# Kernel optimization log

Hardware: AMD Instinct MI355X
Metric: run time of the kernel (lower is better)

Reference implementation:

```python
import jax
import jax.numpy as jnp
from jax import lax

D_MODEL = 1024
BATCH = 4
SEQ = 4096
DEPTH = 2

GRID_W = 64
CTX_LEN = 256
Q_BLOCK = 128
ROPE_THETA = 10000.0
NORM_EPS = 1e-6

GQA_HEADS = 8
GQA_KV_HEADS = 2
GQA_GROUP = GQA_HEADS // GQA_KV_HEADS
GQA_HEAD_DIM = 64
GQA_SCALE = GQA_HEAD_DIM ** -0.5

RWKV_HEADS = 8
RWKV_HEAD = 64
RWKV_DIM = RWKV_HEADS * RWKV_HEAD
DECAY_LORA = 64
AAA_LORA = 64
GATE_LORA = 128
LNX_EPS = 64e-5

MLA_HEADS = 8
Q_LORA = 384
KV_LORA = 256
QK_NOPE = 64
QK_ROPE = 32
V_HEAD = 64
MLA_SCALE = (QK_NOPE + QK_ROPE) ** -0.5

N_BRANCH = 3
BRANCH_W = 512
D_FF = 4 * D_MODEL

RWKV_SPLITS = (RWKV_DIM, RWKV_DIM, RWKV_DIM, 2 * DECAY_LORA, 2 * AAA_LORA, GATE_LORA)
RWKV_IN = 3 * RWKV_DIM + 2 * DECAY_LORA + 2 * AAA_LORA + GATE_LORA
SPLIT_SIZES = (GQA_HEADS * GQA_HEAD_DIM, GQA_KV_HEADS * GQA_HEAD_DIM, GQA_KV_HEADS * GQA_HEAD_DIM,
               RWKV_IN, Q_LORA, KV_LORA, QK_ROPE, N_BRANCH * D_MODEL)
N_IN = sum(SPLIT_SIZES)


def split_last(t, sizes):
    out, start = [], 0
    for s in sizes:
        out.append(t[..., start:start + s])
        start += s
    return out


def rms_norm(x, gain, eps=NORM_EPS):
    xf = x.astype(jnp.float32)
    y = xf * lax.rsqrt(jnp.mean(xf * xf, axis=-1, keepdims=True) + eps)
    return (y * gain.astype(jnp.float32)).astype(x.dtype)


def modulate(h, shift, scale):
    return h * (1.0 + scale) + shift


def rope_1d(x, pos):
    n = x.shape[-1] // 2
    inv_freq = ROPE_THETA ** (-jnp.arange(n, dtype=jnp.float32) / n)
    ang = pos.astype(jnp.float32)[:, None] * inv_freq[None, :]
    cos = jnp.cos(ang)[None, :, None, :]
    sin = jnp.sin(ang)[None, :, None, :]
    xf = x.astype(jnp.float32)
    x1, x2 = xf[..., :n], xf[..., n:]
    return jnp.concatenate([x1 * cos - x2 * sin, x1 * sin + x2 * cos], axis=-1).astype(x.dtype)


def axial_rope(x, rows, cols):
    half = x.shape[-1] // 2
    return jnp.concatenate([rope_1d(x[..., :half], rows), rope_1d(x[..., half:], cols)], axis=-1)


def block_attention(q, k, v, scale):
    b, t, hk, g, dq = q.shape
    nb = t // Q_BLOCK
    qb = jnp.moveaxis(q.reshape(b, nb, Q_BLOCK, hk, g, dq), 1, 0)

    def one_block(qi):
        s = jnp.einsum('bqhgd,bkhd->bhgqk', qi, k, preferred_element_type=jnp.float32) * scale
        p = jax.nn.softmax(s, axis=-1).astype(v.dtype)
        return jnp.einsum('bhgqk,bkhe->bqhge', p, v)

    o = lax.map(one_block, qb)
    return jnp.moveaxis(o, 0, 1).reshape(b, t, hk, g, v.shape[-1])


def gqa_branch(p_ctx, p_lat, q_gain, k_gain, pos, ctx_out):
    def heads(t, n):
        return t.reshape(t.shape[0], t.shape[1], n, GQA_HEAD_DIM)

    def keys_values(p, pos_):
        k = rms_norm(heads(p[1], GQA_KV_HEADS), k_gain)
        if pos_ is not None:
            k = axial_rope(k, *pos_)
        return k, heads(p[2], GQA_KV_HEADS)

    def queries(p, pos_):
        q = rms_norm(heads(p[0], GQA_HEADS), q_gain)
        if pos_ is not None:
            q = axial_rope(q, *pos_)
        return q.reshape(q.shape[0], q.shape[1], GQA_KV_HEADS, GQA_GROUP, GQA_HEAD_DIM)

    k_c, v_c = keys_values(p_ctx, None)
    k_l, v_l = keys_values(p_lat, pos)
    b, t = p_lat[0].shape[:2]
    y_lat = block_attention(queries(p_lat, pos), jnp.concatenate([k_c, k_l], axis=1),
                            jnp.concatenate([v_c, v_l], axis=1), GQA_SCALE).reshape(b, t, GQA_HEADS * GQA_HEAD_DIM)
    y_ctx = None
    if ctx_out:
        bc, tc = p_ctx[0].shape[:2]
        y_ctx = block_attention(queries(p_ctx, None), k_c, v_c, GQA_SCALE).reshape(bc, tc, GQA_HEADS * GQA_HEAD_DIM)
    return y_ctx, y_lat


def centred_shift(u, mu):
    zero = jnp.zeros_like(u[:, :1])
    prev = jnp.concatenate([zero, u[:, :-1]], axis=1)
    nxt = jnp.concatenate([u[:, 1:], zero], axis=1)
    return u + mu[0] * (prev - u) + mu[1] * (nxt - u)


def wkv7_scan(state0, r, decay, k, v, a_vec, b_vec, reverse, emit):
    def step(S, inp):
        r_t, w_t, k_t, v_t, a_t, b_t = inp
        sa = jnp.einsum('bhvk,bhk->bhv', S, a_t)
        S = S * w_t[:, :, None, :] + sa[..., None] * b_t[:, :, None, :] + v_t[..., None] * k_t[:, :, None, :]
        y = jnp.einsum('bhvk,bhk->bhv', S, r_t) if emit else None
        return S, y

    xs = tuple(jnp.moveaxis(t, 1, 0) for t in (r, decay, k, v, a_vec, b_vec))
    S, ys = lax.scan(step, state0, xs, reverse=reverse)
    return S, (jnp.moveaxis(ys, 0, 1) if emit else None)


def rwkv7_branch(u_ctx, u_lat, w0, w2, a0, a2, g2, k_k, k_a, r_k, ln_w, ln_b, ctx_out):
    out_dtype = u_lat.dtype
    k_a_h = k_a.reshape(RWKV_HEADS, RWKV_HEAD).astype(jnp.float32)

    def heads(t):
        return t.reshape(t.shape[0], t.shape[1], RWKV_HEADS, RWKV_HEAD)

    def prep(u):
        r, k, v, wd, ad, gd = split_last(u.astype(jnp.float32), RWKV_SPLITS)
        kk = heads(k * k_k)
        kk = kk / jnp.maximum(jnp.sqrt(jnp.sum(kk * kk, axis=-1, keepdims=True)), 1e-12)
        return heads(r), heads(k), heads(v), kk, wd, ad, gd

    def direction_inputs(k, kk, wd, ad, d):
        wd_d = wd[..., d * DECAY_LORA:(d + 1) * DECAY_LORA]
        ad_d = ad[..., d * AAA_LORA:(d + 1) * AAA_LORA]
        w_log = -jax.nn.softplus(-(w0[d] + jnp.tanh(wd_d) @ w2[d])) - 0.5
        decay = heads(jnp.exp(-jnp.exp(w_log)))
        a = heads(jax.nn.sigmoid(a0[d] + ad_d @ a2[d]))
        k_d = k * (1.0 + (a - 1.0) * k_a_h)
        return decay, k_d, -kk, kk * a

    def bonus(r, k_d, v):
        return jnp.sum(r * k_d * r_k, axis=-1, keepdims=True) * v

    def finish(y, bon, gd):
        b, t = y.shape[:2]
        mu = jnp.mean(y, axis=-1, keepdims=True)
        var = jnp.mean(jnp.square(y - mu), axis=-1, keepdims=True)
        yn = ((y - mu) * lax.rsqrt(var + LNX_EPS)).reshape(b, t, RWKV_DIM) * ln_w + ln_b
        out = (yn + bon.reshape(b, t, RWKV_DIM)) * (jax.nn.sigmoid(gd) @ g2)
        return out.astype(out_dtype)

    r_c, k_c, v_c, kk_c, wd_c, ad_c, gd_c = prep(u_ctx)
    r_l, k_l, v_l, kk_l, wd_l, ad_l, gd_l = prep(u_lat)
    state0 = jnp.zeros((u_ctx.shape[0], RWKV_HEADS, RWKV_HEAD, RWKV_HEAD), jnp.float32)
    ys_c, bs_c, ys_l, bs_l = [], [], [], []
    for d in range(2):
        rev = d == 1
        dec_c, kd_c, av_c, bv_c = direction_inputs(k_c, kk_c, wd_c, ad_c, d)
        s_ctx, y_c = wkv7_scan(state0, r_c, dec_c, kd_c, v_c, av_c, bv_c, rev, ctx_out)
        dec_l, kd_l, av_l, bv_l = direction_inputs(k_l, kk_l, wd_l, ad_l, d)
        _, y_l = wkv7_scan(s_ctx, r_l, dec_l, kd_l, v_l, av_l, bv_l, rev, True)
        ys_l.append(y_l)
        bs_l.append(bonus(r_l, kd_l, v_l))
        if ctx_out:
            ys_c.append(y_c)
            bs_c.append(bonus(r_c, kd_c, v_c))
    y_lat = finish(ys_l[0] + ys_l[1], bs_l[0] + bs_l[1], gd_l)
    y_ctx = finish(ys_c[0] + ys_c[1], bs_c[0] + bs_c[1], gd_c) if ctx_out else None
    return y_ctx, y_lat


def mla_branch(p_ctx, p_lat, q_norm, q_up, kv_norm, kv_up, pos, ctx_out):
    def keys_values(p, pos_):
        kv_down, k_rope = p[1], p[2]
        b, t = kv_down.shape[:2]
        kv = (rms_norm(kv_down, kv_norm) @ kv_up).reshape(b, t, MLA_HEADS, QK_NOPE + V_HEAD)
        k_rope = k_rope[:, :, None, :]
        if pos_ is not None:
            k_rope = axial_rope(k_rope, *pos_)
        k = jnp.concatenate([kv[..., :QK_NOPE], jnp.broadcast_to(k_rope, (b, t, MLA_HEADS, QK_ROPE))], axis=-1)
        return k, kv[..., QK_NOPE:]

    def queries(p, pos_):
        q_down = p[0]
        b, t = q_down.shape[:2]
        q = (rms_norm(q_down, q_norm) @ q_up).reshape(b, t, MLA_HEADS, QK_NOPE + QK_ROPE)
        if pos_ is not None:
            q = jnp.concatenate([q[..., :QK_NOPE], axial_rope(q[..., QK_NOPE:], *pos_)], axis=-1)
        return q[:, :, :, None, :]

    k_c, v_c = keys_values(p_ctx, None)
    k_l, v_l = keys_values(p_lat, pos)
    b, t = p_lat[0].shape[:2]
    y_lat = block_attention(queries(p_lat, pos), jnp.concatenate([k_c, k_l], axis=1),
                            jnp.concatenate([v_c, v_l], axis=1), MLA_SCALE).reshape(b, t, MLA_HEADS * V_HEAD)
    y_ctx = None
    if ctx_out:
        bc, tc = p_ctx[0].shape[:2]
        y_ctx = block_attention(queries(p_ctx, None), k_c, v_c, MLA_SCALE).reshape(bc, tc, MLA_HEADS * V_HEAD)
    return y_ctx, y_lat


def merge_branches(ys, gate_logits, w_branch, w_out):
    d = w_out.shape[0]
    gates = jax.nn.sigmoid(gate_logits)
    mixed = gates[..., :d] * (ys[0] @ w_branch[0])
    for i in range(1, N_BRANCH):
        mixed = mixed + gates[..., i * d:(i + 1) * d] * (ys[i] @ w_branch[i])
    return mixed @ w_out


def sqrelu_mlp(h, w1, w2):
    return jnp.square(jax.nn.relu(h @ w1)) @ w2


def setup_inputs(seed: int = 0) -> dict:
    key = jax.random.key(seed)
    keys = iter(jax.random.split(key, 48))
    f32 = jnp.float32
    L, D = DEPTH, D_MODEL

    def normal(shape, scale):
        return jax.random.normal(next(keys), shape, f32) * scale

    def uniform(shape, lo, hi):
        return jax.random.uniform(next(keys), shape, f32, lo, hi)

    return {
        'x': normal((BATCH, SEQ, D), 1.0),
        'c': normal((BATCH, D), 1.0),
        'ctx': normal((BATCH, CTX_LEN, D), 1.0),
        'c_ctx': normal((D,), 1.0),
        'w_mod': normal((L, D, 6 * D), 0.5 * D ** -0.5),
        'b_mod': normal((L, 6 * D), 0.02),
        'g_norm1': 1.0 + normal((L, D), 0.02),
        'g_norm2': 1.0 + normal((L, D), 0.02),
        'w_in': normal((L, D, N_IN), D ** -0.5),
        'gqa_q_gain': 1.0 + normal((L, GQA_HEAD_DIM), 0.02),
        'gqa_k_gain': 1.0 + normal((L, GQA_HEAD_DIM), 0.02),
        'rwkv_shift_mu': uniform((L, 2, RWKV_IN), 0.0, 0.5),
        'rwkv_w0': uniform((L, 2, RWKV_DIM), -6.0, -1.0),
        'rwkv_w2': normal((L, 2, DECAY_LORA, RWKV_DIM), 0.1 * DECAY_LORA ** -0.5),
        'rwkv_a0': normal((L, 2, RWKV_DIM), 0.1),
# ... rest of the reference not shown
```

## Files before the change

kernel.hip:

```cpp
#include <hip/hip_runtime.h>
#include <hip/hip_bf16.h>
#include <cstdio>
#include <cstdint>

#ifndef ONE_LAUNCH
#define ONE_LAUNCH 1
#define P2_WGS 8
#endif

constexpr int DM = 1024, NB = 4, SEQ = 4096, CTX = 256, RPB = SEQ + CTX  , MROWS = NB * RPB  , HM = 2 * RPB  ;
constexpr int NIN = 6432, PPW = 3584  , NGATE = 3072;
constexpr int C_GQ = 0, C_GK = 512, C_GV = 640, C_RW = 768, C_QD = 2688, C_KVD = 3072, C_KR = 3328, C_GATE = 3360;
constexpr int RW_R = 0, RW_K = 512, RW_V = 1024, RW_WD = 1536, RW_AD = 1664, RW_GD = 1792, RWIN = 1920;
constexpr int DFF = 4096;
constexpr float NORM_EPS = 1e-6f, LNX_EPS = 64e-5f;

__device__ __forceinline__ int otid() { int t = threadIdx.x; asm volatile("" : "+v"(t)); return t; }
namespace pg8 {
#define PG8_LAS __attribute__((address_space(3)))
typedef unsigned short bf16_t;
typedef short bf16x8 __attribute__((ext_vector_type(8)));
typedef float f32x4 __attribute__((ext_vector_type(4)));
typedef unsigned u32x4 __attribute__((ext_vector_type(4)));
constexpr int BM = 256, BK = 64, HALF = 128, HTB = HALF * BK * 2, STAGE_BYTES = 8 * HTB, NXCD = 8, WGM = 8;

__host__ __device__ __forceinline__ int lds_byte(int r, int c) { const int st = (r >> 4) * 2 + (c >> 5), rr = r & 15, cc = c & 31, ob = rr * 64 + cc * 2; return st * 1024 + (ob ^ (((ob >> 9) & 1) << 5)); }
__host__ __device__ __forceinline__ void stage_rc(int b, int& R, int& C) { const int st = b / 1024, sb = b % 1024, swz = sb ^ (((sb >> 9) & 1) << 5); R = (st >> 1) * 16 + swz / 64; C = (st & 1) * 32 + (swz % 64) / 2; }
__host__ __device__ __forceinline__ int perm32(int rho) { const int n = rho >> 4, i = rho & 15; return 8 * (i >> 2) + 4 * n + (i & 3); }

struct Unit { int pm, pn, ka; };
struct Gemm { const bf16_t* A; const bf16_t* Bt; int lda, ldb, K; };

struct TileOrder {
    int nM, nN, nwg, G, c, skipctx;
    __device__ void init(int nM_, int nN_, int G_, int c_, int skip_) { nM = nM_; nN = nN_; nwg = nM * nN; G = G_; c = c_; skipctx = skip_; }
    __device__ bool next(int i, Unit& u) const {
        const long L = (long)i * G + c; if (L >= nwg) return false;
        int wgid = (int)L; { const int q = nwg / NXCD, r = nwg % NXCD, xcd = wgid % NXCD, off = wgid / NXCD; wgid = (xcd < r ? xcd * (q + 1) : r * (q + 1) + (xcd - r) * q) + off; }
        const int nig = WGM * nN, gid = wgid / nig, fm = gid * WGM, gsz = (nM - fm) < WGM ? (nM - fm) : WGM;
        u.pm = fm + ((wgid % nig) % gsz); u.pn = (wgid % nig) / gsz; u.ka = 0;
        if (skipctx) u.pm = u.pm + u.pm / 16 + 1;
        return true;
    }
    __device__ __forceinline__ void a_ready(const Unit&) const {}
    __device__ __forceinline__ void done(const Unit&) const {}
};

struct CtxSplitOrder {
    int G, c, kslice;
    __device__ void init(int G_, int c_, int kslice_) { G = G_; c = c_; kslice = kslice_; }
    __device__ bool next(int i, Unit& u) const { const int L = i * G + c; if (L >= 64) return false; const int t = L >> 2; u.pm = (t >> 2) * 17; u.pn = t & 3; u.ka = (L & 3) * kslice; return true; }
    __device__ __forceinline__ void a_ready(const Unit&) const {}
    __device__ __forceinline__ void done(const Unit&) const {}
};
__device__ __forceinline__ unsigned cvt_pk_bf16(float lo, float hi) { unsigned r; asm volatile("v_cvt_pk_bf16_f32 %0, %1, %2" : "=v"(r) : "v"(lo), "v"(hi)); return r; }
__device__ __forceinline__ float bf_lo(unsigned w) { return __uint_as_float(w << 16); }
__device__ __forceinline__ float bf_hi(unsigned w) { return __uint_as_float(w & 0xffff0000u); }

enum { EPI_BF16 = 0, EPI_RELU2 = 1, EPI_SIGMOID = 2, EPI_ROWSCALE = 3, EPI_MLAQ = 4, EPI_GATEMUL0 = 5, EPI_GATEMUL = 6, EPI_RESID = 7 };
// ... 599 lines not shown
      o[0] = A9_MFMA(PAF(0), VFR(0), o[0]); o[1] = A9_MFMA(PAF(0), VFR(4), o[1]); o[0] = A9_MFMA(PAF(1), VFR(1), o[0]); o[1] = A9_MFMA(PAF(1), VFR(5), o[1]);
      o[0] = A9_MFMA(PAF(2), VFR(2), o[0]); o[1] = A9_MFMA(PAF(2), VFR(6), o[1]); o[0] = A9_MFMA(PAF(3), VFR(3), o[0]); o[1] = A9_MFMA(PAF(3), VFR(7), o[1]); }
    { auto rr = __builtin_amdgcn_permlane32_swap(__float_as_uint(l_reg), __float_as_uint(l_reg), false, false); l_reg = __uint_as_float(rr[0]) + __uint_as_float(rr[1]); }
    if (hi == 0) wsf[32 + r32] = l_reg; asm volatile("s_waitcnt lgkmcnt(0)" ::: "memory");
    float rli[16];
#pragma unroll
    for (int r = 0; r < 16; ++r) rli[r] = __builtin_amdgcn_rcpf(wsf[32 + crow(r, hi)]);
    bf16* Ow = a.O + (long)(wid * QBLK) * a.ldo; unsigned short* stg = (unsigned short*)(lds + LDS_OST) + wid * 2048;
#pragma unroll
    for (int r = 0; r < 16; ++r) { const int orow = crow(r, hi);
#pragma unroll
        for (int d0 = 0; d0 < 2; ++d0) { const float v = o[d0][r] * rli[r]; const unsigned u = __float_as_uint(v); stg[orow * 64 + d0 * 32 + r32] = (unsigned short)((u + 0x7fffu + ((u >> 16) & 1u)) >> 16); } }
    asm volatile("s_waitcnt lgkmcnt(0)" ::: "memory");
#pragma unroll
    for (int i = 0; i < 4; ++i) { const int row = i * 8 + (lane >> 3), ch = lane & 7; *(u32x4*)(Ow + (long)row * a.ldo + ch * 8) = *(const u32x4*)(stg + row * 64 + ch * 8); }
    asm volatile("s_waitcnt lgkmcnt(0)\n\ts_barrier" ::: "memory");
#undef DMA_K
#undef DMA_V
#undef ROT
#undef RS3
#undef EX
#undef RESC
#undef PKW
#undef PAF
#undef VFR
#undef VRD
#undef KRD
#undef ENDW
#undef GAP3
#undef GAP2
#undef GAPB
#undef STEP
}
#undef A9_SBAR
#undef A9_PIN
#undef A9_MFMA
#undef A9_WAIT_BAR
}

constexpr size_t MiB = 1u << 20;
constexpr size_t WS_CTL = 0, CTL_BYTES = 1 * MiB;
constexpr size_t WS_MOD = 1 * MiB;
constexpr size_t WS_T16C = WS_MOD + 256 * 1024, WS_T16S = WS_T16C + 4096, WS_T8C = WS_T16S + 4096, WS_T8S = WS_T8C + 2048;
constexpr size_t WS_RSQ = WS_MOD + 320 * 1024, WS_RSKV = WS_RSQ + 64 * 1024;
constexpr size_t WS_TAB = WS_MOD + 512 * 1024;
constexpr size_t WS_WT = 3 * MiB;
constexpr size_t WT_IN = 0, WT_G = WT_IN + (size_t)PPW * DM * 2, WT_QU = WT_G + (size_t)NGATE * DM * 2, WT_KVU = WT_QU + (size_t)768 * 384 * 2, WT_BR = WT_KVU + (size_t)1024 * 256 * 2,
                 WT_OUT = WT_BR + (size_t)3 * DM * 512 * 2, WT_F1 = WT_OUT + (size_t)DM * DM * 2, WT_F2 = WT_F1 + (size_t)DFF * DM * 2, WT_END = WT_F2 + (size_t)DM * DFF * 2;
static_assert(WT_END <= 36 * MiB, "weights");
constexpr size_t WS_CTXX = WS_WT + 36 * MiB;
constexpr size_t WS_XN = WS_CTXX + 4 * MiB;
constexpr size_t WS_HALF = WS_XN + 34 * MiB;
constexpr int NUNIT = 32 * (RPB / 32);
constexpr size_t H_PP = 0, H_QM = H_PP + (size_t)HM * PPW * 2, H_KVM = H_QM + (size_t)HM * 768 * 2, H_MO = H_KVM + (size_t)HM * 1024 * 2, H_PHI = H_MO + (size_t)HM * 512 * 2,
                 H_PSI = H_PHI + (size_t)NUNIT * 8192, H_GC = H_PSI + (size_t)NUNIT * 8192, H_END = H_GC + (size_t)NUNIT * 256;
constexpr size_t WS_END = WS_HALF + H_END;
static_assert(WS_END + 12 * MiB <= 256 * MiB, "workspace (the 12 MiB after WS_END hold transient scratch: pass-3 parking / split-K slabs)");
constexpr size_t WS_GB = WS_HALF + H_PHI, WS_MIX = WS_GB + (size_t)HM * 3 * DM * 2;
constexpr size_t WS_G0 = WS_HALF + H_KVM, WS_G1 = WS_HALF + H_PHI, WS_G2 = WS_G1 + (size_t)HM * DM * 2;
static_assert(WS_G2 + (size_t)HM * DM * 2 <= WS_HALF + H_PSI, "gate buffers");
constexpr size_t WS_HID = WS_HALF;
static_assert(WS_MIX + (size_t)HM * DM * 2 <= WS_HALF + H_GC && WS_HID + (size_t)MROWS * DFF * 2 <= WS_END, "overlays");
constexpr int CW_BAR = 4096, CW_ATT = 16384;

#define GAS __attribute__((address_space(1)))
#define LAS __attribute__((address_space(3)))
typedef unsigned short bf16;
typedef unsigned v4u __attribute__((ext_vector_type(4)));
typedef float f32x4 __attribute__((ext_vector_type(4)));
typedef float f32x8 __attribute__((ext_vector_type(8)));
#define LDS_WAIT() asm volatile("s_waitcnt lgkmcnt(0)" ::: "memory")
__device__ __forceinline__ unsigned f2bf(float f) { unsigned u = __builtin_bit_cast(unsigned, f); return (u + 0x7fffu + ((u >> 16) & 1u)) >> 16; }
__device__ __forceinline__ unsigned pk2(float lo, float hi) { return f2bf(lo) | (f2bf(hi) << 16); }
__device__ __forceinline__ float bf2f(unsigned short h) { return __uint_as_float((unsigned)h << 16); }

#define XB_TMO      128
#define XB_XCNT(j)  (256  + 64 * (j))
#define XB_XSUB(j)  (1280 + 64 * (j))
#define XB_XGEN(j)  (2304 + 64 * (j))
#define XB_TOP      3328
#define XB_TOPGEN   3392
#define XCD_BAR_WORDS 3456
#define XB_SPIN_CAP (1u << 22)
__device__ __forceinline__ unsigned xb_ld(unsigned* p)              { return __hip_atomic_load(p, __ATOMIC_RELAXED, __HIP_MEMORY_SCOPE_AGENT); }
__device__ __forceinline__ unsigned xb_add(unsigned* p, unsigned v) { return __hip_atomic_fetch_add(p, v, __ATOMIC_RELAXED, __HIP_MEMORY_SCOPE_AGENT); }
__device__ __forceinline__ unsigned xb_xcc_id() { return (unsigned)__builtin_amdgcn_s_getreg((3 << 11) | 20) & 0xFu; }
#define XB_SPIN(cond, bar) do { unsigned _sp = 0; while (cond) { __builtin_amdgcn_s_sleep(1); \
    if ((++_sp & 255u) == 0u) { if (xb_ld(&(bar)[XB_TMO])) break; if (_sp > XB_SPIN_CAP) { atomicAdd(&(bar)[XB_TMO], 1u); break; } } } } while (0)
struct XcdBarrier { unsigned* bar; unsigned x; volatile LAS unsigned* st; };
__device__ __forceinline__ XcdBarrier xcd_barrier_post(unsigned* bar, volatile LAS unsigned* st) {
    XcdBarrier b; b.bar = bar; b.x = xb_xcc_id(); b.st = st;
    if (threadIdx.x == 0) (void)xb_add(&bar[XB_XCNT(b.x)], 1u);
    return b;
}
__device__ __forceinline__ void xcd_barrier_complete(unsigned* bar, unsigned x, unsigned& nloc, unsigned& nx) {
    const unsigned G = gridDim.x * gridDim.y * gridDim.z;
    unsigned sum, cnt, mine, sp = 0u;
    for (;;) {
        sum = 0u; cnt = 0u; mine = 0u;
#pragma unroll
        for (unsigned j = 0; j < 16; ++j) { const unsigned c = xb_ld(&bar[XB_XCNT(j)]); sum += c; cnt += (c > 0u) ? 1u : 0u; mine = (j == x) ? c : mine; }
        if (sum == G) break;
        __builtin_amdgcn_s_sleep(1);
        if ((++sp & 255u) == 0u) { if (xb_ld(&bar[XB_TMO])) break; if (sp > XB_SPIN_CAP) { atomicAdd(&bar[XB_TMO], 1u); break; } }
    }
    nloc = mine > 0u ? mine : 1u; nx = cnt > 0u ? cnt : 1u;
}
__device__ __forceinline__ void xcd_barrier(const XcdBarrier& b) {
// ... 119 lines not shown
        int r = it; const int lane = FLANE();
        if (r < I_A) { p0_transpose_item(win, NIN, 0, DM, 3360, (bf16*)(wt + WT_IN), nullptr, scr, r, lane, DM); continue; } r -= I_A;
        if (r < I_B) { p0_transpose_item(win, NIN, C_GATE, DM, NGATE, (bf16*)(wt + WT_G), nullptr, scr, r, lane, DM); continue; } r -= I_B;
        if (r < I_C2) { p0_transpose_item(inp(I_QUP) + (size_t)l * 384 * 768, 768, 0, 384, 768, (bf16*)(wt + WT_QU), inp(I_QNORM) + l * 384, scr, r, lane, 384); continue; } r -= I_C2;
        if (r < I_D) { p0_transpose_item(inp(I_KVUP) + (size_t)l * 256 * 1024, 1024, 0, 256, 1024, (bf16*)(wt + WT_KVU), inp(I_KVNORM) + l * 256, scr, r, lane, 256); continue; } r -= I_D;
        if (r < 3 * I_E) { const int i = r / I_E; p0_transpose_item(inp(I_WBR) + (size_t)(l * 3 + i) * 512 * DM, DM, 0, 512, DM, (bf16*)(wt + WT_BR) + (size_t)i * DM * 512, nullptr, scr, r % I_E, lane, 512); continue; } r -= 3 * I_E;
        if (r < I_F) { p0_transpose_item(inp(I_WOUT) + (size_t)l * DM * DM, DM, 0, DM, DM, (bf16*)(wt + WT_OUT), nullptr, scr, r, lane, DM); continue; } r -= I_F;
        if (r < I_G) { p0_transpose_item(inp(I_FF1) + (size_t)l * DM * DFF, DFF, 0, DM, DFF, (bf16*)(wt + WT_F1), nullptr, scr, r, lane, DM); continue; } r -= I_G;
        p0_transpose_item(inp(I_FF2) + (size_t)l * DFF * DM, DM, 0, DFF, DM, (bf16*)(wt + WT_F2), nullptr, scr, r, lane, DFF);
    }
    { v4u* z = (v4u*)((bf16*)(wt + WT_IN) + (size_t)3360 * DM); const int nz = 224 * DM * 2 / 16; unsigned z0; asm volatile("v_mov_b32 %0, 0" : "=v"(z0));
      for (int i = F.bid * 512 + FTID(); i < nz; i += F.G * 512) z[i] = (v4u){z0, z0, z0, z0}; }
}

__device__ __forceinline__ void ph_norm(Frame& F, int l, const float* xl, const float* xc, const float* g, int which, bool skipctx, const float* part = nullptr) {
    const int gw = F.bid * NWAVES + FWAVE(), NGW = F.G * NWAVES;
    const float* mod = (const float*)(F.ws + WS_MOD) + (size_t)l * 5 * 6144;
    bf16* XN = (bf16*)(F.ws + WS_XN);
    for (int m = gw; m < MROWS; m += NGW) {
        const int b = m / RPB, s = m % RPB; if (skipctx && s < CTX) continue;
        const f32x4* xr = (const f32x4*)xrow_ptr(xl, xc, m) + FLANE();
        const float* mv = mod + (size_t)((s < CTX) ? 4 : b) * 6144 + which * 3072;
        f32x4 v[4]; float ss = 0.f;
#pragma unroll
        for (int j = 0; j < 4; ++j) { v[j] = xr[64 * j];
            if (part && s < CTX) { const f32x4* pr = (const f32x4*)(part + (size_t)(b * CTX + s) * DM) + FLANE() + 64 * j; v[j] = v[j] + pr[0] + pr[262144] + pr[524288]; }
            ss += (v[j].x * v[j].x + v[j].y * v[j].y) + (v[j].z * v[j].z + v[j].w * v[j].w); }
        const float rstd = 1.f / sqrtf(wave_sum(ss) * (1.f / DM) + NORM_EPS);
        unsigned long long* o8 = (unsigned long long*)(XN + (size_t)m * DM) + FLANE();
#pragma unroll
        for (int j = 0; j < 4; ++j) { const int c = 4 * FLANE() + 256 * j; const f32x4 gg = *(const f32x4*)(g + c), sh = *(const f32x4*)(mv + c), sc = *(const f32x4*)(mv + 1024 + c);
            const f32x4 y = v[j] * rstd * gg * (sc + 1.0f) + sh;
            o8[64 * j] = (unsigned long long)pk2(y.x, y.y) | ((unsigned long long)pk2(y.z, y.w) << 32); }
    }
}
__device__ __forceinline__ void ph_final(Frame& F) {
    const int gw = F.bid * NWAVES + FWAVE(), NGW = F.G * NWAVES; const float* g = inp(I_GFIN);
    for (int m = gw; m < NB * SEQ; m += NGW) {
        f32x4* xr = (f32x4*)(F.out + (size_t)m * DM) + FLANE(); f32x4 v[4]; float ss = 0.f;
#pragma unroll
        for (int j = 0; j < 4; ++j) { v[j] = xr[64 * j]; ss += (v[j].x * v[j].x + v[j].y * v[j].y) + (v[j].z * v[j].z + v[j].w * v[j].w); }
        const float rstd = 1.f / sqrtf(wave_sum(ss) * (1.f / DM) + NORM_EPS);
#pragma unroll
        for (int j = 0; j < 4; ++j) { const f32x4 gg = *(const f32x4*)(g + 4 * FLANE() + 256 * j); xr[64 * j] = v[j] * rstd * gg; }
    }
}

__device__ __forceinline__ void ph_prep(Frame& F, int l, int half) {
    const int gw = F.bid * NWAVES + FWAVE(), NGW = F.G * NWAVES, lane = FLANE();
    bf16* PP = (bf16*)(F.ws + WS_HALF + H_PP);
    const float* t16c = (const float*)(F.ws + WS_T16C); const float* t16s = (const float*)(F.ws + WS_T16S); const float* t8c = (const float*)(F.ws + WS_T8C); const float* t8s = (const float*)(F.ws + WS_T8S);
    float* rsq = (float*)(F.ws + WS_RSQ); float* rskv = (float*)(F.ws + WS_RSKV);
    const float* qg = inp(I_QGAIN) + l * 64; const float* kg = inp(I_KGAIN) + l * 64;
    const int n3 = NUNIT - 2 * NGW; const bool skew = n3 > 0 && n3 < NGW; const int wp = skew ? gw - n3 : gw, NWP = skew ? NGW - n3 : NGW;
    for (int m = wp; m < HM; m += NWP) {
        if (wp < 0) break;
        const int s = m % RPB; const bool lat = s >= CTX; const int tt = s - CTX, pr = (tt >> 6) & 63, pc = tt & 63;
        bf16* row = PP + (size_t)m * PPW;
        for (int part = 0; part < 2; ++part) {
            if (part == 1 && lane >= 16) break;
            bf16* p = row + (part == 0 ? C_GQ : C_GK) + lane * 8; const float* gain = part == 0 ? qg : kg;
            const v4u w = *(const v4u*)p; float v[8] = {pg8::bf_lo(w.x), pg8::bf_hi(w.x), pg8::bf_lo(w.y), pg8::bf_hi(w.y), pg8::bf_lo(w.z), pg8::bf_hi(w.z), pg8::bf_lo(w.w), pg8::bf_hi(w.w)};
            float ss = 0; for (int e = 0; e < 8; ++e) ss += v[e] * v[e];
            ss += __shfl_xor(ss, 1); ss += __shfl_xor(ss, 2); ss += __shfl_xor(ss, 4);
            const float rstd = 1.f / sqrtf(ss * (1.f / 64.f) + NORM_EPS); const int j = lane & 7;
            const float qs = (part == 0) ? 0.125f * 1.4426950408889634f : 1.f;
            for (int e = 0; e < 8; ++e) v[e] = v[e] * (rstd * qs) * gain[j * 8 + e];
            float pv[8]; for (int e = 0; e < 8; ++e) pv[e] = __shfl_xor(v[e], 2);
            if (lat) { const int pos = (j < 4) ? pr : pc; const int f0 = 8 * (j & 1);
                for (int e = 0; e < 8; ++e) { const float c = t16c[pos * 16 + f0 + e], sn = t16s[pos * 16 + f0 + e]; v[e] = ((j & 2) == 0) ? v[e] * c - pv[e] * sn : pv[e] * sn + v[e] * c; } }
            v4u o; o.x = pk2(v[0], v[1]); o.y = pk2(v[2], v[3]); o.z = pk2(v[4], v[5]); o.w = pk2(v[6], v[7]); *(v4u*)p = o;
        }
        if (lane < 4) {
            bf16* p = row + C_KR + lane * 8; const v4u w = *(const v4u*)p; float v[8] = {pg8::bf_lo(w.x), pg8::bf_hi(w.x), pg8::bf_lo(w.y), pg8::bf_hi(w.y), pg8::bf_lo(w.z), pg8::bf_hi(w.z), pg8::bf_lo(w.w), pg8::bf_hi(w.w)};
            float pv[8]; for (int e = 0; e < 8; ++e) pv[e] = __shfl_xor(v[e], 1);
            if (lat) { const int pos = (lane < 2) ? pr : pc;
                for (int e = 0; e < 8; ++e) { const float c = t8c[pos * 8 + e], sn = t8s[pos * 8 + e]; v[e] = ((lane & 1) == 0) ? v[e] * c - pv[e] * sn : pv[e] * sn + v[e] * c; } }
            v4u o; o.x = pk2(v[0], v[1]); o.y = pk2(v[2], v[3]); o.z = pk2(v[4], v[5]); o.w = pk2(v[6], v[7]); *(v4u*)p = o;
        }
        { float sq = 0, skv = 0;
          if (lane < 48) { const v4u w = *(const v4u*)(row + C_QD + lane * 8); const float v[8] = {pg8::bf_lo(w.x), pg8::bf_hi(w.x), pg8::bf_lo(w.y), pg8::bf_hi(w.y), pg8::bf_lo(w.z), pg8::bf_hi(w.z), pg8::bf_lo(w.w), pg8::bf_hi(w.w)}; for (int e = 0; e < 8; ++e) sq += v[e] * v[e]; }
          if (lane < 32) { const v4u w = *(const v4u*)(row + C_KVD + lane * 8); const float v[8] = {pg8::bf_lo(w.x), pg8::bf_hi(w.x), pg8::bf_lo(w.y), pg8::bf_hi(w.y), pg8::bf_lo(w.z), pg8::bf_hi(w.z), pg8::bf_lo(w.w), pg8::bf_hi(w.w)}; for (int e = 0; e < 8; ++e) skv += v[e] * v[e]; }
          sq = wave_sum(sq); skv = wave_sum(skv);
          if (lane == 0) { rsq[m] = (0.10206207261596575f * 1.4426950408889634f) / sqrtf(sq * (1.f / 384.f) + NORM_EPS);     rskv[m] = 1.f / sqrtf(skv * (1.f / 256.f) + NORM_EPS); } }
    }
}
__device__ __forceinline__ void shifted8(const bf16* PP, int m, int cc0, const float* mu, float (&u)[8]) {
    const int s = m % RPB; const float fp = (s != 0 && s != CTX) ? 1.f : 0.f, fn = (s != CTX - 1 && s != RPB - 1) ? 1.f : 0.f;
    const int mp = m > 0 ? m - 1 : 0, mn = m < HM - 1 ? m + 1 : HM - 1;
    const v4u w = *(const v4u*)(PP + (size_t)m * PPW + C_RW + cc0), wp = *(const v4u*)(PP + (size_t)mp * PPW + C_RW + cc0), wn = *(const v4u*)(PP + (size_t)mn * PPW + C_RW + cc0);
    const f32x4 m0a = *(const f32x4*)(mu + cc0), m0b = *(const f32x4*)(mu + cc0 + 4), m1a = *(const f32x4*)(mu + RWIN + cc0), m1b = *(const f32x4*)(mu + RWIN + cc0 + 4);
    const float c[8] = {pg8::bf_lo(w.x), pg8::bf_hi(w.x), pg8::bf_lo(w.y), pg8::bf_hi(w.y), pg8::bf_lo(w.z), pg8::bf_hi(w.z), pg8::bf_lo(w.w), pg8::bf_hi(w.w)};
    const float a[8] = {pg8::bf_lo(wp.x), pg8::bf_hi(wp.x), pg8::bf_lo(wp.y), pg8::bf_hi(wp.y), pg8::bf_lo(wp.z), pg8::bf_hi(wp.z), pg8::bf_lo(wp.w), pg8::bf_hi(wp.w)};
    const float n[8] = {pg8::bf_lo(wn.x), pg8::bf_hi(wn.x), pg8::bf_lo(wn.y), pg8::bf_hi(wn.y), pg8::bf_lo(wn.z), pg8::bf_hi(wn.z), pg8::bf_lo(wn.w), pg8::bf_hi(wn.w)};
#pragma unroll
    for (int e = 0; e < 8; ++e) { const float m0 = (e < 4 ? m0a[e & 3] : m0b[e & 3]), m1 = (e < 4 ? m1a[e & 3] : m1b[e & 3]); u[e] = c[e] + m0 * (fp * a[e] - c[e]) + m1 * (fn * n[e] - c[e]); }
}
namespace rk {
using bf16x8 = __attribute__((ext_vector_type(8))) short;
using f32x16 = __attribute__((ext_vector_type(16))) float;
using u32x4 = __attribute__((ext_vector_type(4))) unsigned;
typedef float f32x2_t __attribute__((ext_vector_type(2))); typedef __bf16 bf16x2_t __attribute__((ext_vector_type(2)));
#define RK_DI __device__ __forceinline__
RK_DI f32x16 RK_MF(bf16x8 a, bf16x8 b, f32x16 c) { return __builtin_amdgcn_mfma_f32_32x32x16_bf16(a, b, c, 0, 0, 0); }
constexpr int NH = 8;
RK_DI unsigned cvt2(float lo, float hi) { f32x2_t v = {lo, hi}; bf16x2_t b = __builtin_convertvector(v, bf16x2_t); return __builtin_bit_cast(unsigned, b); }
RK_DI float lo16(unsigned w) { return __uint_as_float(w << 16); }
// ... 380 lines not shown
                for (int reg = 0; reg < 16; ++reg) ylds[(Iv * 16 + reg) * 64 + lane] = Y[Iv][reg]; }
        __builtin_amdgcn_sched_barrier(0); }
    f32x16 YT[2];
#pragma unroll
    for (int Iv = 0; Iv < 2; ++Iv)
#pragma unroll
        for (int d = 0; d < 8; ++d) { const unsigned w = ypark[(Iv * 8 + d) * 64 + lane]; YT[Iv][2 * d] = ylds[(Iv * 16 + 2 * d) * 64 + lane] + lo16(w); YT[Iv][2 * d + 1] = ylds[(Iv * 16 + 2 * d + 1) * 64 + lane] + hi16(w); }
    Ctx c; setup_ctx(c, ws, sb, l, bl, hd, 0, c32, lane);
    RK_WAIT_LDS(); stage_slice(c, 1, RW_GD); stage_slice(c, 2, RW_GD + 64); RK_WAIT_DMA();
    float sm = 0.f;
#pragma unroll
    for (int Iv = 0; Iv < 2; ++Iv)
#pragma unroll
        for (int reg = 0; reg < 16; ++reg) sm += YT[Iv][reg];
    sm += __shfl_xor(sm, 32); const float mean = sm * (1.f / 64.f); float vq = 0.f;
#pragma unroll
    for (int Iv = 0; Iv < 2; ++Iv)
#pragma unroll
        for (int reg = 0; reg < 16; ++reg) { YT[Iv][reg] -= mean; vq += YT[Iv][reg] * YT[Iv][reg]; }
    vq += __shfl_xor(vq, 32); const float rstd = 1.f / sqrtf(vq * (1.f / 64.f) + LNX_EPS);
    const bf16* g2P = (const bf16*)(ws + WS_TAB + 524288) + (size_t)hd * 8192;
    const float* lnw = inp(I_LNW) + l * 512 + hd * 64; const float* lnb = inp(I_LNB) + l * 512 + hd * 64;
    bf16x8 sgp[4][2];
#pragma unroll
    for (int Ii = 0; Ii < 4; ++Ii) { f32x16 t = load_o2(c, 1 + (Ii >> 1), Ii & 1, RW_GD + 32 * Ii);
#pragma unroll
        for (int reg = 0; reg < 16; ++reg) t[reg] = sigm(t[reg]);
        sgp[Ii][0] = pack<0>(t); sgp[Ii][1] = pack<1>(t); __builtin_amdgcn_sched_barrier(0); }
    RK_WAIT_LDS(); LAS unsigned char* st = c.sb + SBUF;
#pragma unroll
    for (int Iv = 0; Iv < 2; ++Iv) {
        f32x16 gt = f32x16{};
#pragma unroll
        for (int Ii = 0; Ii < 4; ++Ii)
#pragma unroll
            for (int S = 0; S < 2; ++S) { gt = RK_MF(*(const bf16x8*)(g2P + ((Ii * 2 + Iv) * 2 + S) * 512 + c.lofs), sgp[Ii][S], gt); if (S) RK_STAGE(gt); }
        const f32x16 vt = load_o2(c, 0, Iv, RW_V + hd * 64 + 32 * Iv);
#pragma unroll
        for (int g = 0; g < 4; ++g) { const int v0 = 32 * Iv + 8 * g + 4 * h; const f32x4 lw = *(const f32x4*)(lnw + v0), lb = *(const f32x4*)(lnb + v0); float o[4];
#pragma unroll
            for (int j = 0; j < 4; ++j) { const int reg = 4 * g + j; o[j] = (YT[Iv][reg] * rstd * lw[j] + lb[j] + bons * vt[reg]) * gt[reg]; }
            *(LAS unsigned long long*)(st + r * 144 + 2 * v0) = (unsigned long long)cvt2(o[0], o[1]) | ((unsigned long long)cvt2(o[2], o[3]) << 32); }
    }
    asm volatile("s_waitcnt lgkmcnt(0)" ::: "memory");
    bf16* RO = (bf16*)(ws + WS_HALF + H_PP) + (size_t)c.m0 * PPW + C_QD + hd * 64;
#pragma unroll
    for (int i = 0; i < 4; ++i) { const int id = i * 64 + lane, row = id >> 3, ch = id & 7; const u32x4 v = *(const LAS u32x4*)(st + row * 144 + ch * 16); *(u32x4*)(RO + (size_t)row * PPW + ch * 8) = v; }
    asm volatile("s_waitcnt lgkmcnt(0)" ::: "memory");
}
}

__device__ __forceinline__ void ph_rwkv1(Frame& F, int l) {
    const int gw = F.bid * NWAVES + FWAVE(), NGW = F.G * NWAVES; LAS unsigned char* sb = F.lds + FWAVE() * (4 * rk::SBUF);
#pragma unroll 1
    for (int u = gw; u < NUNIT; u += NGW) rk::pass1_unit(F.ws, sb, l, u, otid() & 63);
    asm volatile("s_waitcnt vmcnt(0) lgkmcnt(0)" ::: "memory");
}
__device__ __forceinline__ void ph_rwkv3(Frame& F, int l, bool ctx_emit) {
    const int gw = F.bid * NWAVES + FWAVE(), NGW = F.G * NWAVES; LAS unsigned char* sb = F.lds + FWAVE() * (4 * rk::SBUF);
    unsigned* ypark = (unsigned*)(F.ws + WS_END) + (size_t)gw * 1024;
    const int per = ctx_emit ? rk::NSUB : rk::NSUB - 8, nun = 16 * per;
#pragma unroll 1
    for (int j = gw; j < nun; j += NGW) { const int v3 = (j / per) * rk::NSUB + (rk::NSUB - per) + j % per; rk::pass3_unit(F.ws, sb, l, v3, otid() & 63, ypark); }
    asm volatile("s_waitcnt vmcnt(0) lgkmcnt(0)" ::: "memory");
}
__device__ __forceinline__ void ph_mixer(Frame& F, int l, int half, int rep) {
    const bool ctx_out = (l == 0);
#ifdef EXTRA_P2
    if (F.bid < 4 && rep == 0) rk::pass2_chain(F.ws, F.bid * 8 + FWAVE(), otid() & 63, false);
#endif
    if (F.bid < 16 && rep == 0 && FWAVE() < 4) { const int ch = F.bid * 4 + FWAVE(); rk::pass2_half(F.ws, ch >> 1, ch & 1, otid() & 63); }
    __syncthreads();
    unsigned* ctr = F.ctl + CW_ATT + ((l * 2 + half) * 2 + rep) * 64;
    LAS unsigned* slot = (LAS unsigned*)(F.lds + MISC_OFF);
    const bf16* PP = (const bf16*)(F.ws + WS_HALF + H_PP); const bf16* QM = (const bf16*)(F.ws + WS_HALF + H_QM); const bf16* KVM = (const bf16*)(F.ws + WS_HALF + H_KVM);
    bf16* MO = (bf16*)(F.ws + WS_HALF + H_MO); bf16* DUM = (bf16*)(F.ws + WS_END);
    const int nunits = ctx_out ? 544 : 512;
    for (;;) {
        if (FTID() == 0) slot[0] = atomicAdd(ctr, 1u);
        __syncthreads();
        const int u = (int)slot[0];
        __syncthreads();
        if (u >= nunits) break;
        int type, bl, h, qb, nkeys, qrow0;
        if (u < 512) { type = u >> 8; const int v = u & 255; bl = v >> 7; h = (v >> 4) & 7; qb = v & 15; nkeys = RPB; qrow0 = bl * RPB + CTX + qb * 256; }
        else { const int v = u - 512; type = v >> 4; bl = (v >> 3) & 1; h = v & 7; qb = 0; nkeys = CTX; qrow0 = bl * RPB; }
        const int krow0 = bl * RPB;
        att::Args a;
        if (type == 0) {
            a.Q = QM + (size_t)qrow0 * 768 + h * 96; a.ldq = 768; a.K0 = KVM + (size_t)krow0 * 1024 + h * 128; a.ldk0 = 1024; a.K1 = PP + (size_t)krow0 * PPW + C_KR; a.ldk1 = PPW;
            a.V = KVM + (size_t)krow0 * 1024 + h * 128 + 64; a.ldv = 1024; a.O = (rep ? DUM : MO) + (size_t)qrow0 * 512 + h * 64; a.ldo = 512; a.nkeys = nkeys;
            a.rope_t0 = (u < 512) ? qb * 256 : -1; a.tc = (const float*)(F.ws + WS_T8C); a.ts = (const float*)(F.ws + WS_T8S);
            at96::Args b; b.Q = a.Q; b.ldq = a.ldq; b.K0 = a.K0; b.ldk0 = a.ldk0; b.K1 = a.K1; b.ldk1 = a.ldk1; b.V = a.V; b.ldv = a.ldv; b.O = a.O; b.ldo = a.ldo; b.nkeys = a.nkeys;
            b.rope_t0 = a.rope_t0; b.tc = a.tc; b.ts = a.ts;
            at96::unit(b, (char*)F.ldsg);
        } else {
            const int kvh = h >> 2;
            a.Q = PP + (size_t)qrow0 * PPW + C_GQ + h * 64; a.ldq = PPW; a.K0 = PP + (size_t)krow0 * PPW + C_GK + kvh * 64; a.ldk0 = PPW; a.K1 = a.K0; a.ldk1 = PPW;
            a.V = PP + (size_t)krow0 * PPW + C_GV + kvh * 64; a.ldv = PPW; a.O = rep ? DUM + (size_t)qrow0 * 512 + h * 64 : (bf16*)PP + (size_t)qrow0 * PPW + C_GQ + h * 64; a.ldo = rep ? 512 : PPW; a.nkeys = nkeys; a.rope_t0 = -1; a.tc = nullptr; a.ts = nullptr;
            at64::Args b; b.Q = a.Q; b.ldq = a.ldq; b.K = a.K0; b.ldk = a.ldk0; b.V = a.V; b.ldv = a.ldv; b.O = a.O; b.ldo = a.ldo; b.nkeys = a.nkeys;
            at64::unit(b, (char*)F.ldsg);
        }
    }
}

enum { OP_W0 = 0, OP_NORM1, OP_INPROJ, OP_PREP, OP_UP, OP_MIXER, OP_FINISH, OP_GATE, OP_MERGE, OP_WOUT, OP_NORM2, OP_FFUP, OP_FFDOWN, OP_FINAL };
constexpr int N_PHASES = 40;
__global__ void __launch_bounds__(NWAVES * 64, 2) trunk_fwd(Args args) {
    extern __shared__ __attribute__((aligned(16))) unsigned char lds[];
    Frame F;
    F.lds = (LAS unsigned char*)lds; F.ldsg = lds;
    F.G = gridDim.x; F.bid = blockIdx.x; F.ws = args.ws; F.ctl = (unsigned*)(args.ws + WS_CTL); F.out = args.out;
    volatile LAS unsigned* MISC = (volatile LAS unsigned*)(F.lds + MISC_OFF);
    for (int u = threadIdx.x; u < 32; u += NWAVES * 64) MISC[u] = 0u;
    __syncthreads();
    const int lo = args.ph_lo, hi = args.ph_hi;
    XcdBarrier bar = xcd_barrier_post(F.ctl + CW_BAR, MISC + 8);
#ifdef EXTRA_OP
    for (int pp = 2 * lo; pp < 2 * hi; ++pp) { const int p = pp >> 1, rep = pp & 1;
#else
    for (int p = lo; p < hi; ++p) { const int rep = 0;
#endif
        GAS unsigned char* wsg_ = (GAS unsigned char*)args.ws; GAS float* outg_ = (GAS float*)args.out; int bid_ = blockIdx.x, G_ = gridDim.x;
        asm volatile("" : "+s"(wsg_), "+s"(outg_), "+s"(bid_), "+s"(G_));
        unsigned char* ws = (unsigned char*)wsg_; float* outp = (float*)outg_;
        F.ws = ws; F.out = outp; F.bid = bid_; F.G = G_; F.ctl = (unsigned*)(ws + WS_CTL);
        unsigned char* wt = ws + WS_WT; const bf16* XN = (const bf16*)(ws + WS_XN); float* ctxx = (float*)(ws + WS_CTXX);
        int op, l = 0, half = 0;
        if (p == 0) op = OP_W0; else if (p == N_PHASES - 1) op = OP_FINAL;
        else { const int q = p - 1, r = q % 19; l = q / 19; if (r == 0) op = OP_NORM1; else if (r <= 8) { half = 0; op = OP_INPROJ + (r - 1); } else if (r <= 15) { half = 1; op = OP_PREP + (r - 9); } else op = OP_NORM2 + (r - 16); }
#ifdef ONLY_OP
        op = ONLY_OP;
#endif
#ifdef EXTRA_OP
        if (rep && op != EXTRA_OP) continue;
#endif
        const float* xl = (l == 0) ? inp(I_X) : F.out; const float* xc = (l == 0) ? inp(I_CTX) : ctxx;
        const bool ctx_out = (l == 0);
        const int nMf = ctx_out ? 68 : 64, nMh = ctx_out ? 34 : 32, skipf = ctx_out ? 0 : 1;
        switch (op) {
        case OP_W0: ph_weights(F, 0); break;
        case OP_NORM1: if (l == 1) ph_weights(F, 1); ph_norm(F, l, xl, xc, inp(I_G1) + l * DM, 0, false, (l == 1) ? (const float*)(ws + WS_END) : nullptr); break;
#define RUN_INPROJ(hh) do { pg8::Gemm g_{XN + (size_t)(hh) * HM * DM, (const bf16*)(wt + WT_IN), DM, DM, DM}; pg8::TileOrder S_; S_.init(HM / 256, PPW / 256, F.G, F.bid, 0); \
            pg8::Epi<pg8::EPI_BF16> E_{}; E_.O = (bf16*)(ws + WS_HALF + H_PP); E_.ldc = PPW; pg8::gemm_phase<pg8::Epi<pg8::EPI_BF16>, pg8::TileOrder, true>(F.lds, g_, S_, E_); } while (0)
        case OP_INPROJ: RUN_INPROJ(half); break;
        case OP_PREP: if (rep == 0) ph_prep(F, l, half); ph_rwkv1(F, l); break;
        case OP_UP: {
            { pg8::Gemm g{(const bf16*)(ws + WS_HALF + H_PP) + C_QD, (const bf16*)(wt + WT_QU), PPW, 384, 384}; pg8::TileOrder S; S.init(HM / 256, 3, F.G, F.bid, 0);
              pg8::Epi<pg8::EPI_ROWSCALE> E{}; E.O = (bf16*)(ws + WS_HALF + H_QM); E.ldc = 768; E.rs = (const float*)(ws + WS_RSQ);
              pg8::gemm_phase<pg8::Epi<pg8::EPI_ROWSCALE>, pg8::TileOrder, true>(F.lds, g, S, E); }
            { pg8::Gemm g{(const bf16*)(ws + WS_HALF + H_PP) + C_KVD, (const bf16*)(wt + WT_KVU), PPW, 256, 256}; pg8::TileOrder S; S.init(HM / 256, 4, F.G, (F.bid + 102) % F.G, 0);
              pg8::Epi<pg8::EPI_ROWSCALE> E{}; E.O = (bf16*)(ws + WS_HALF + H_KVM); E.ldc = 1024; E.rs = (const float*)(ws + WS_RSKV);
              pg8::gemm_phase<pg8::Epi<pg8::EPI_ROWSCALE>, pg8::TileOrder, true>(F.lds, g, S, E); } } break;
        case OP_MIXER: ph_mixer(F, l, half, rep); break;
        case OP_FINISH: ph_rwkv3(F, l, ctx_out); if (ctx_out) __syncthreads(); break;
        case OP_GATE: {
            const int gs = ctx_out ? 16 : 0;
            if (F.bid >= gs) { pg8::Gemm g{XN + (size_t)half * HM * DM, (const bf16*)(wt + WT_G), DM, DM, DM}; pg8::TileOrder S; S.init(nMh, 12, F.G - gs, F.bid - gs, skipf);
                pg8::Epi<pg8::EPI_SIGMOID> E{}; E.O = (bf16*)(ws + WS_G0); E.O1 = (bf16*)(ws + WS_G1); E.O2 = (bf16*)(ws + WS_G2); E.ldc = DM;
                pg8::gemm_phase<pg8::Epi<pg8::EPI_SIGMOID>, pg8::TileOrder, true>(F.lds, g, S, E); } } break;
        case OP_MERGE: {
            for (int i = 0; i < 3; ++i) {
                const bf16* A = (i == 0) ? (const bf16*)(ws + WS_HALF + H_PP) + C_GQ : (i == 1) ? (const bf16*)(ws + WS_HALF + H_PP) + C_QD : (const bf16*)(ws + WS_HALF + H_MO);
                pg8::Gemm g{A, (const bf16*)(wt + WT_BR) + (size_t)i * DM * 512, (i == 2) ? 512 : PPW, 512, 512}; pg8::TileOrder S; S.init(nMh, 4, F.G, F.bid, skipf);
                pg8::Epi<pg8::EPI_GATEMUL> E{}; E.O = (bf16*)(ws + WS_MIX); E.ldc = DM; E.G = (const bf16*)(ws + ((i == 0) ? WS_G0 : (i == 1) ? WS_G1 : WS_G2)); E.ldg = DM; E.first = (i == 0);
                pg8::gemm_phase<pg8::Epi<pg8::EPI_GATEMUL>, pg8::TileOrder, true>(F.lds, g, S, E); }
            } break;
        case OP_WOUT: {
            pg8::Gemm g{(const bf16*)(ws + WS_MIX), (const bf16*)(wt + WT_OUT), DM, DM, DM}; pg8::TileOrder S; S.init(nMh, 4, F.G, F.bid, skipf);
            pg8::Epi<pg8::EPI_RESID> E{}; E.xsl = xl; E.xsc = xc; E.xdl = F.out; E.xdc = ctxx; E.gate = (const float*)(ws + WS_MOD) + (size_t)l * 5 * 6144 + 2048; E.pm_off = half * 34; E.part = nullptr; E.kslice = 1;
            pg8::gemm_phase<pg8::Epi<pg8::EPI_RESID>, pg8::TileOrder, true>(F.lds, g, S, E);
            if (half == 0) RUN_INPROJ(1);
            } break;
        case OP_NORM2: ph_norm(F, l, F.out, ctxx, inp(I_G2) + l * DM, 1, !ctx_out); break;
        case OP_FFUP: {
            pg8::Gemm g{XN, (const bf16*)(wt + WT_F1), DM, DM, DM}; pg8::TileOrder S; S.init(nMf, 16, F.G, F.bid, skipf);
            pg8::Epi<pg8::EPI_RELU2> E{}; E.O = (bf16*)(ws + WS_HID); E.ldc = DFF;
            pg8::gemm_phase<pg8::Epi<pg8::EPI_RELU2>, pg8::TileOrder, true>(F.lds, g, S, E); } break;
        case OP_FFDOWN: {
            pg8::Gemm g{(const bf16*)(ws + WS_HID), (const bf16*)(wt + WT_F2), DFF, DFF, DFF}; pg8::TileOrder S; S.init(64, 4, F.G, F.bid, 1);
            pg8::Epi<pg8::EPI_RESID> E{}; E.xsl = F.out; E.xsc = ctxx; E.xdl = F.out; E.xdc = ctxx; E.gate = (const float*)(ws + WS_MOD) + (size_t)l * 5 * 6144 + 5120; E.pm_off = 0; E.part = nullptr; E.kslice = 1;
            pg8::gemm_phase<pg8::Epi<pg8::EPI_RESID>, pg8::TileOrder, true>(F.lds, g, S, E);
            if (ctx_out) { pg8::Gemm g2{(const bf16*)(ws + WS_HID), (const bf16*)(wt + WT_F2), DFF, DFF, DFF / 4}; pg8::CtxSplitOrder S2; S2.init(F.G, F.bid, DFF / 4);
                E.part = (float*)(ws + WS_END); E.kslice = DFF / 4; pg8::gemm_phase<pg8::Epi<pg8::EPI_RESID>, pg8::CtxSplitOrder, true>(F.lds, g2, S2, E); } } break;
        default: ph_final(F); break;
        }
        if (op == OP_FINISH && ctx_out) continue;
#ifdef EXTRA_OP
        if (pp + 1 < 2 * hi) xcd_barrier(bar);
#else
        if (p + 1 < hi) xcd_barrier(bar);
#endif
    }
}

extern "C" void kernel_launch(void* const* d_in, const int* in_sizes, int n_in, void* d_out, int out_size, void* d_ws, size_t ws_size, hipStream_t stream) {
    static int grid = 0;
    if (grid == 0) {
        if (n_in != 31 || out_size != NB * SEQ * DM || ws_size < WS_END + 12 * MiB) { fprintf(stderr, "kernel_launch: unexpected shapes (n_in %d out %d ws %zu, need ws >= %zu)\n", n_in, out_size, ws_size, (size_t)WS_END); grid = -1; return; }
        int dev = 0, cus = 0;
        if (hipGetDevice(&dev) != hipSuccess || hipDeviceGetAttribute(&cus, hipDeviceAttributeMultiprocessorCount, dev) != hipSuccess) { grid = -1; return; }
        if (hipFuncSetAttribute((const void*)trunk_fwd, hipFuncAttributeMaxDynamicSharedMemorySize, LDS_BYTES) != hipSuccess) { fprintf(stderr, "kernel_launch: hipFuncSetAttribute failed\n"); grid = -1; return; }
        grid = cus;
    }
    if (grid < 0) return;
    (void)hipMemsetAsync((char*)d_ws + WS_CTL, 0, CTL_BYTES, stream);
    Args a{};
    for (int i = 0; i < 31; ++i) a.in[i] = (const float*)d_in[i];
    a.out = (float*)d_out; a.ws = (unsigned char*)d_ws;
#if ONE_LAUNCH
// ... 7 lines not shown
```

Baseline: 3.597 ms.

## Shard attention work queue per XCD, pad KV stride, rebalance RWKV tail units

Replaces the single global atomic counter for mixer attention units with eight per-XCD counters. Each workgroup starts on its own queue and steals from the others in turn, which cuts atomic contention and improves L2 locality. It also pads the MLA KV buffer row stride from 1024 to 1088 to avoid cache/channel aliasing, and routes leftover RWKV pass-1 and pass-3 tail units to specific wave subsets for a fixed grid size. Gate GEMM start is shifted to 32 workgroups when context output is produced. The hardcoded NGW==2048 assumptions tie the balancing to one grid size.

```diff
diff --git a/kernel.hip b/kernel.hip
--- a/kernel.hip
+++ b/kernel.hip
@@ -5,6 +5,7 @@
 
 #ifndef ONE_LAUNCH
 #define ONE_LAUNCH 1
+#define P3X_WGS 32
 #define P2_WGS 8
 #endif
 
@@ -710,8 +711,9 @@
 constexpr size_t WS_XN = WS_CTXX + 4 * MiB;
 constexpr size_t WS_HALF = WS_XN + 34 * MiB;
 constexpr int NUNIT = 32 * (RPB / 32);
-constexpr size_t H_PP = 0, H_QM = H_PP + (size_t)HM * PPW * 2, H_KVM = H_QM + (size_t)HM * 768 * 2, H_MO = H_KVM + (size_t)HM * 1024 * 2, H_PHI = H_MO + (size_t)HM * 512 * 2,
-                 H_PSI = H_PHI + (size_t)NUNIT * 8192, H_GC = H_PSI + (size_t)NUNIT * 8192, H_END = H_GC + (size_t)NUNIT * 256;
+constexpr int KVP = 1088;
+constexpr size_t H_PP = 0, H_QM = H_PP + (size_t)HM * PPW * 2, H_KVM = H_QM + (size_t)HM * 768 * 2, H_MO = H_KVM + (size_t)HM * KVP * 2, H_PHI = H_MO + (size_t)HM * 512 * 2,
+                 H_PSI = H_PHI + (size_t)NUNIT * 8192, H_GC = H_PSI + (size_t)NUNIT * 8192, H_END = H_GC;
 constexpr size_t WS_END = WS_HALF + H_END;
 static_assert(WS_END + 12 * MiB <= 256 * MiB, "workspace (the 12 MiB after WS_END hold transient scratch: pass-3 parking / split-K slabs)");
 constexpr size_t WS_GB = WS_HALF + H_PHI, WS_MIX = WS_GB + (size_t)HM * 3 * DM * 2;
@@ -937,7 +939,8 @@
     const float* t16c = (const float*)(F.ws + WS_T16C); const float* t16s = (const float*)(F.ws + WS_T16S); const float* t8c = (const float*)(F.ws + WS_T8C); const float* t8s = (const float*)(F.ws + WS_T8S);
     float* rsq = (float*)(F.ws + WS_RSQ); float* rskv = (float*)(F.ws + WS_RSKV);
     const float* qg = inp(I_QGAIN) + l * 64; const float* kg = inp(I_KGAIN) + l * 64;
-    const int n3 = NUNIT - 2 * NGW; const bool skew = n3 > 0 && n3 < NGW; const int wp = skew ? gw - n3 : gw, NWP = skew ? NGW - n3 : NGW;
+    const bool skew = NGW == 2048; const int wv = FWAVE(); const bool third = skew && F.bid < 64 && wv < 4;
+    const int wp = !skew ? gw : third ? -1 : (F.bid < 64 ? F.bid * 4 + (wv - 4) : 256 + (F.bid - 64) * 8 + wv), NWP = skew ? NGW - 256 : NGW;
     for (int m = wp; m < HM; m += NWP) {
         if (wp < 0) break;
         const int s = m % RPB; const bool lat = s >= CTX; const int tt = s - CTX, pr = (tt >> 6) & 63, pc = tt & 63;
@@ -1424,8 +1427,14 @@
 
 __device__ __forceinline__ void ph_rwkv1(Frame& F, int l) {
     const int gw = F.bid * NWAVES + FWAVE(), NGW = F.G * NWAVES; LAS unsigned char* sb = F.lds + FWAVE() * (4 * rk::SBUF);
+    const bool skew = NGW == 2048;
 #pragma unroll 1
-    for (int u = gw; u < NUNIT; u += NGW) rk::pass1_unit(F.ws, sb, l, u, otid() & 63);
+    for (int r = 0;; ++r) {
+        int u = gw + r * NGW;
+        if (skew && r == 2) u = (F.bid < 64 && FWAVE() < 4) ? 2 * NGW + F.bid * 4 + FWAVE() : NUNIT;
+        if (u >= NUNIT) break;
+        rk::pass1_unit(F.ws, sb, l, u, otid() & 63);
+    }
     asm volatile("s_waitcnt vmcnt(0) lgkmcnt(0)" ::: "memory");
 }
 __device__ __forceinline__ void ph_rwkv3(Frame& F, int l, bool ctx_emit) {
@@ -1433,7 +1442,11 @@
     unsigned* ypark = (unsigned*)(F.ws + WS_END) + (size_t)gw * 1024;
     const int per = ctx_emit ? rk::NSUB : rk::NSUB - 8, nun = 16 * per;
 #pragma unroll 1
-    for (int j = gw; j < nun; j += NGW) { const int v3 = (j / per) * rk::NSUB + (rk::NSUB - per) + j % per; rk::pass3_unit(F.ws, sb, l, v3, otid() & 63, ypark); }
+    for (int r = 0;; ++r) {
+        int j = gw + r * NGW;
+        if (r == 1 && NGW == 2048) j = (F.bid < P3X_WGS && FWAVE() < 4) ? NGW + F.bid * 4 + FWAVE() : nun;
+        if (j >= nun) break;
+        const int v3 = (j / per) * rk::NSUB + (rk::NSUB - per) + j % per; rk::pass3_unit(F.ws, sb, l, v3, otid() & 63, ypark); }
     asm volatile("s_waitcnt vmcnt(0) lgkmcnt(0)" ::: "memory");
 }
 __device__ __forceinline__ void ph_mixer(Frame& F, int l, int half, int rep) {
@@ -1443,26 +1456,28 @@
 #endif
     if (F.bid < 16 && rep == 0 && FWAVE() < 4) { const int ch = F.bid * 4 + FWAVE(); rk::pass2_half(F.ws, ch >> 1, ch & 1, otid() & 63); }
     __syncthreads();
-    unsigned* ctr = F.ctl + CW_ATT + ((l * 2 + half) * 2 + rep) * 64;
+    unsigned* ctr0 = F.ctl + CW_ATT + ((l * 2 + half) * 2 + rep) * 8 * 64;
     LAS unsigned* slot = (LAS unsigned*)(F.lds + MISC_OFF);
     const bf16* PP = (const bf16*)(F.ws + WS_HALF + H_PP); const bf16* QM = (const bf16*)(F.ws + WS_HALF + H_QM); const bf16* KVM = (const bf16*)(F.ws + WS_HALF + H_KVM);
     bf16* MO = (bf16*)(F.ws + WS_HALF + H_MO); bf16* DUM = (bf16*)(F.ws + WS_END);
-    const int nunits = ctx_out ? 544 : 512;
+    const int nper = ctx_out ? 68 : 64;
+    int xk = 0;
     for (;;) {
-        if (FTID() == 0) slot[0] = atomicAdd(ctr, 1u);
+        const int xq = (F.bid + xk) & 7;
+        if (FTID() == 0) slot[0] = atomicAdd(ctr0 + xq * 64, 1u);
         __syncthreads();
-        const int u = (int)slot[0];
+        const int v = (int)slot[0];
         __syncthreads();
-        if (u >= nunits) break;
-        int type, bl, h, qb, nkeys, qrow0;
-        if (u < 512) { type = u >> 8; const int v = u & 255; bl = v >> 7; h = (v >> 4) & 7; qb = v & 15; nkeys = RPB; qrow0 = bl * RPB + CTX + qb * 256; }
-        else { const int v = u - 512; type = v >> 4; bl = (v >> 3) & 1; h = v & 7; qb = 0; nkeys = CTX; qrow0 = bl * RPB; }
+        if (v >= nper) { if (++xk == 8) break; continue; }
+        int type, bl, h, qb, nkeys, qrow0; const bool lat_u = v < 64;
+        { int p; if (lat_u) { type = v >> 5; p = 2 * xq + ((v >> 4) & 1); qb = v & 15; nkeys = RPB; } else { const int w = v - 64; type = w >> 1; p = 2 * xq + (w & 1); qb = 0; nkeys = CTX; }
+          bl = p >> 3; h = p & 7; qrow0 = lat_u ? bl * RPB + CTX + qb * 256 : bl * RPB; }
         const int krow0 = bl * RPB;
         att::Args a;
         if (type == 0) {
-            a.Q = QM + (size_t)qrow0 * 768 + h * 96; a.ldq = 768; a.K0 = KVM + (size_t)krow0 * 1024 + h * 128; a.ldk0 = 1024; a.K1 = PP + (size_t)krow0 * PPW + C_KR; a.ldk1 = PPW;
-            a.V = KVM + (size_t)krow0 * 1024 + h * 128 + 64; a.ldv = 1024; a.O = (rep ? DUM : MO) + (size_t)qrow0 * 512 + h * 64; a.ldo = 512; a.nkeys = nkeys;
-            a.rope_t0 = (u < 512) ? qb * 256 : -1; a.tc = (const float*)(F.ws + WS_T8C); a.ts = (const float*)(F.ws + WS_T8S);
+            a.Q = QM + (size_t)qrow0 * 768 + h * 96; a.ldq = 768; a.K0 = KVM + (size_t)krow0 * KVP + h * 128; a.ldk0 = KVP; a.K1 = PP + (size_t)krow0 * PPW + C_KR; a.ldk1 = PPW;
+            a.V = KVM + (size_t)krow0 * KVP + h * 128 + 64; a.ldv = KVP; a.O = (rep ? DUM : MO) + (size_t)qrow0 * 512 + h * 64; a.ldo = 512; a.nkeys = nkeys;
+            a.rope_t0 = lat_u ? qb * 256 : -1; a.tc = (const float*)(F.ws + WS_T8C); a.ts = (const float*)(F.ws + WS_T8S);
             at96::Args b; b.Q = a.Q; b.ldq = a.ldq; b.K0 = a.K0; b.ldk0 = a.ldk0; b.K1 = a.K1; b.ldk1 = a.ldk1; b.V = a.V; b.ldv = a.ldv; b.O = a.O; b.ldo = a.ldo; b.nkeys = a.nkeys;
             b.rope_t0 = a.rope_t0; b.tc = a.tc; b.ts = a.ts;
             at96::unit(b, (char*)F.ldsg);
@@ -1522,12 +1537,12 @@
               pg8::Epi<pg8::EPI_ROWSCALE> E{}; E.O = (bf16*)(ws + WS_HALF + H_QM); E.ldc = 768; E.rs = (const float*)(ws + WS_RSQ);
               pg8::gemm_phase<pg8::Epi<pg8::EPI_ROWSCALE>, pg8::TileOrder, true>(F.lds, g, S, E); }
             { pg8::Gemm g{(const bf16*)(ws + WS_HALF + H_PP) + C_KVD, (const bf16*)(wt + WT_KVU), PPW, 256, 256}; pg8::TileOrder S; S.init(HM / 256, 4, F.G, (F.bid + 102) % F.G, 0);
-              pg8::Epi<pg8::EPI_ROWSCALE> E{}; E.O = (bf16*)(ws + WS_HALF + H_KVM); E.ldc = 1024; E.rs = (const float*)(ws + WS_RSKV);
+              pg8::Epi<pg8::EPI_ROWSCALE> E{}; E.O = (bf16*)(ws + WS_HALF + H_KVM); E.ldc = KVP; E.rs = (const float*)(ws + WS_RSKV);
               pg8::gemm_phase<pg8::Epi<pg8::EPI_ROWSCALE>, pg8::TileOrder, true>(F.lds, g, S, E); } } break;
         case OP_MIXER: ph_mixer(F, l, half, rep); break;
         case OP_FINISH: ph_rwkv3(F, l, ctx_out); if (ctx_out) __syncthreads(); break;
         case OP_GATE: {
-            const int gs = ctx_out ? 16 : 0;
+            const int gs = ctx_out ? P3X_WGS : 0;
             if (F.bid >= gs) { pg8::Gemm g{XN + (size_t)half * HM * DM, (const bf16*)(wt + WT_G), DM, DM, DM}; pg8::TileOrder S; S.init(nMh, 12, F.G - gs, F.bid - gs, skipf);
                 pg8::Epi<pg8::EPI_SIGMOID> E{}; E.O = (bf16*)(ws + WS_G0); E.O1 = (bf16*)(ws + WS_G1); E.O2 = (bf16*)(ws + WS_G2); E.ldc = DM;
                 pg8::gemm_phase<pg8::Epi<pg8::EPI_SIGMOID>, pg8::TileOrder, true>(F.lds, g, S, E); } } break;
```

Measured after the change: 3.553 ms. No clear change (-1.2%).
